# Kernel tuning notes

Hardware: AMD Instinct MI355X
Metric: run time of the kernel (lower is better)

## Reference

```python
"""Hybrid diffusion / flow-matching backbone: interleaved short-gated-conv and bidirectional S5 layers over latent tokens, with an un-noised context prefix sharing the trunk weights.

Inputs:  x (BATCH, SEQ, D_MODEL) latent tokens in raster order of a grid of width GRID_W,
         c (BATCH, D_MODEL) conditioning vector, ctx (BATCH, CTX_LEN, D_MODEL) context tokens,
         c_ctx (D_MODEL,) learned modulation vector for context tokens, plus per-layer parameters.
Output:  latent stream (BATCH, SEQ, D_MODEL).
Layer i uses mixer (i mod 2): 0 = short gated conv (LFM2 style, axial on the latent grid), 1 = bidirectional S5.
Each layer: x <- LayerNorm(alpha * x + gate * Mixer(x * (1 + scale) + shift)) (DeepNorm post-norm, adaLN modulation).
"""
import math
import jax, jax.numpy as jnp
from jax import lax

D_MODEL = 1024
BATCH = 2
SEQ = 16384
DEPTH = 2

GRID_W = 64
CTX_LEN = 256
N_MIXERS = 2
EXPAND = 2
E_CONV = EXPAND * D_MODEL
CONV_W = 3
E_SSM = EXPAND * D_MODEL
SSM_GROUP = 16
N_GROUPS = E_SSM // SSM_GROUP
SSM_STATE = 64
SCAN_CHUNK = 128
LN_EPS = 1e-5
DN_ALPHA = (2 * DEPTH) ** 0.25
DN_BETA = (8 * DEPTH) ** -0.25
N_CONV_LAYERS = (DEPTH + 1) // 2
N_SSM_LAYERS = DEPTH // 2


def _layernorm(x, g, b):
    xf = x.astype(jnp.float32)
    mu = jnp.mean(xf, axis=-1, keepdims=True)
    var = jnp.mean(jnp.square(xf - mu), axis=-1, keepdims=True)
    return ((xf - mu) * lax.rsqrt(var + LN_EPS) * g.astype(jnp.float32) + b.astype(jnp.float32)).astype(x.dtype)


def _ada(cvec, w, b):
    m = jax.nn.silu(cvec) @ w + b
    shift, scale, gate = jnp.split(m, 3, axis=-1)
    return shift[..., None, :], scale[..., None, :], gate[..., None, :]


def _shift_conv(u, w, axis):
    n = u.shape[axis]
    pad = [(0, 0)] * u.ndim
    pad[axis] = (1, 1)
    up = jnp.pad(u, pad)
    sl = lambda k: lax.slice_in_dim(up, k, k + n, axis=axis)
    return sl(0) * w[0] + sl(1) * w[1] + sl(2) * w[2]


def _conv_grid(u, w):
    bsz, L, E = u.shape
    rows = L // GRID_W
    half = E // 2
    ug = u.reshape(bsz, rows, GRID_W, E)
    yh = _shift_conv(ug[..., :half], w[:, :half], axis=2)
    yv = _shift_conv(ug[..., half:], w[:, half:], axis=1)
    return jnp.concatenate([yh, yv], axis=-1).reshape(bsz, L, E)


def _conv_mixer(h, w_in, w_conv, w_out, grid):
    bg, cg, v, z = jnp.split(h @ w_in, 4, axis=-1)
    u = cg * v
    yc = _conv_grid(u, w_conv) if grid else _shift_conv(u, w_conv, axis=1)
    return (bg * yc * jax.nn.silu(z)) @ w_out


def _zoh(lam_re, lam_im, log_step, b_re, b_im):
    dt = jnp.exp(log_step)[:, None]
    mag = jnp.exp(lam_re * dt)
    ar = mag * jnp.cos(lam_im * dt)
    ai = mag * jnp.sin(lam_im * dt)
    qr, qi = ar - 1.0, ai
    den = lam_re * lam_re + lam_im * lam_im
    fr = (qr * lam_re + qi * lam_im) / den
    fi = (qi * lam_re - qr * lam_im) / den
    bbr = fr[..., None] * b_re - fi[..., None] * b_im
    bbi = fr[..., None] * b_im + fi[..., None] * b_re
    return ar, ai, bbr, bbi


def _binop(e1, e2):
    a1r, a1i, b1r, b1i = e1
    a2r, a2i, b2r, b2i = e2
    return (a2r * a1r - a2i * a1i,
            a2r * a1i + a2i * a1r,
            a2r * b1r - a2i * b1i + b2r,
            a2r * b1i + a2i * b1r + b2i)


def _s5_scan(u, h0r, h0i, ar, ai, bbr, bbi, c_re, c_im, with_output):
    bsz, L, _ = u.shape
    n_blk = L // SCAN_CHUNK
    ub = u.reshape(bsz, n_blk, SCAN_CHUNK, N_GROUPS, SSM_GROUP).transpose(1, 0, 2, 3, 4)

    def step(carry, u_blk):
        hr, hi = carry
        bur = jnp.einsum('btgp,gnp->btgn', u_blk, bbr)
        bui = jnp.einsum('btgp,gnp->btgn', u_blk, bbi)
        bur = bur.at[:, 0].add(ar * hr - ai * hi)
        bui = bui.at[:, 0].add(ar * hi + ai * hr)
        a_r = jnp.broadcast_to(ar, bur.shape)
        a_i = jnp.broadcast_to(ai, bur.shape)
        _, _, sr, si = lax.associative_scan(_binop, (a_r, a_i, bur, bui), axis=1)
        new = (sr[:, -1], si[:, -1])
        if with_output:
            y = jnp.einsum('btgn,gpn->btgp', sr, c_re) - jnp.einsum('btgn,gpn->btgp', si, c_im)
            return new, y
        return new, None

    h_final, ys = lax.scan(step, (h0r, h0i), ub)
    if with_output:
        ys = ys.transpose(1, 0, 2, 3, 4).reshape(bsz, L, E_SSM)
    return ys, h_final


def _glu_gate_out(y, z, w_glu, b_glu, w_out):
    g = jax.nn.gelu(y)
    g = g * jax.nn.sigmoid(g @ w_glu + b_glu)
    return (g * jax.nn.silu(z)) @ w_out


def _s5_mixer(h_lat, h_ctx, w_in, lam_re, lam_im, log_step, b_re, b_im, c_re, c_im, d,
              w_glu, b_glu, w_out, ctx_out):
    u_l, z_l = jnp.split(h_lat @ w_in, 2, axis=-1)
    pc = h_ctx @ w_in
    u_c = pc[..., :E_SSM]
    y_l = d * u_l
    y_c = d * u_c if ctx_out else None
    for r in range(2):
        ar, ai, bbr, bbi = _zoh(lam_re[r], lam_im[r], log_step[r], b_re[r], b_im[r])
        seq = (lambda t: t[:, ::-1]) if r == 1 else (lambda t: t)
        dtype = jnp.result_type(u_c.dtype, bbr.dtype)
        h0 = jnp.zeros((u_c.shape[0], N_GROUPS, SSM_STATE), dtype)
        yc, hc = _s5_scan(seq(u_c), h0, h0, ar, ai, bbr, bbi, c_re[r], c_im[r], ctx_out)
        yl, _ = _s5_scan(seq(u_l), hc[0], hc[1], ar, ai, bbr, bbi, c_re[r], c_im[r], True)
        y_l = y_l + seq(yl)
        if ctx_out:
            y_c = y_c + seq(yc)
    out_l = _glu_gate_out(y_l, z_l, w_glu, b_glu, w_out)
    out_c = _glu_gate_out(y_c, pc[..., E_SSM:], w_glu, b_glu, w_out) if ctx_out else None
    return out_l, out_c


def setup_inputs(seed: int = 0) -> dict:
    key = jax.random.key(seed)
    ks = jax.random.split(key, 24)
    f32 = jnp.float32
    nrm = lambda k, shape, s: jax.random.normal(k, shape, f32) * s
    nA, nB = N_CONV_LAYERS, N_SSM_LAYERS
    G, N, P = N_GROUPS, SSM_STATE, SSM_GROUP
    return {
        "x": nrm(ks[0], (BATCH, SEQ, D_MODEL), 1.0),
        "c": nrm(ks[1], (BATCH, D_MODEL), 1.0),
        "ctx": nrm(ks[2], (BATCH, CTX_LEN, D_MODEL), 1.0),
        "c_ctx": nrm(ks[3], (D_MODEL,), 1.0),
        "ada_w": nrm(ks[4], (DEPTH, D_MODEL, 3 * D_MODEL), D_MODEL ** -0.5),
        "ada_b": nrm(ks[5], (DEPTH, 3 * D_MODEL), 0.02),
        "ln_g": 1.0 + nrm(ks[6], (DEPTH, D_MODEL), 0.02),
        "ln_b": nrm(ks[7], (DEPTH, D_MODEL), 0.02),
        "conv_w_in": nrm(ks[8], (nA, D_MODEL, 4 * E_CONV), D_MODEL ** -0.5),
        "conv_w": nrm(ks[9], (nA, CONV_W, E_CONV), CONV_W ** -0.5),
        "conv_w_out": nrm(ks[10], (nA, E_CONV, D_MODEL), DN_BETA * E_CONV ** -0.5),
        "ssm_w_in": nrm(ks[11], (nB, D_MODEL, 2 * E_SSM), D_MODEL ** -0.5),
        "ssm_lam_re": -0.5 * jnp.exp(nrm(ks[12], (nB, 2, G, N), 0.05)),
        "ssm_lam_im": jnp.pi * jnp.arange(N, dtype=f32) + nrm(ks[13], (nB, 2, G, N), 0.05),
        "ssm_log_step": jax.random.uniform(ks[14], (nB, 2, G), f32, math.log(1e-3), math.log(1e-1)),
        "ssm_b_re": nrm(ks[15], (nB, 2, G, N, P), (2 * P) ** -0.5),
        "ssm_b_im": nrm(ks[16], (nB, 2, G, N, P), (2 * P) ** -0.5),
        "ssm_c_re": nrm(ks[17], (nB, 2, G, P, N), N ** -0.5),
        "ssm_c_im": nrm(ks[18], (nB, 2, G, P, N), N ** -0.5),
        "ssm_d": nrm(ks[19], (nB, E_SSM), 1.0),
        "ssm_w_glu": nrm(ks[20], (nB, E_SSM, E_SSM), E_SSM ** -0.5),
        "ssm_b_glu": nrm(ks[21], (nB, E_SSM), 0.02),
        "ssm_w_out": nrm(ks[22], (nB, E_SSM, D_MODEL), DN_BETA * E_SSM ** -0.5),
    }


def reference(x, c, ctx, c_ctx, ada_w, ada_b, ln_g, ln_b, conv_w_in, conv_w, conv_w_out,
              ssm_w_in, ssm_lam_re, ssm_lam_im, ssm_log_step, ssm_b_re, ssm_b_im,
              ssm_c_re, ssm_c_im, ssm_d, ssm_w_glu, ssm_b_glu, ssm_w_out):
    for i in range(DEPTH):
        last = i == DEPTH - 1
        is_conv = (i % N_MIXERS) == 0
        j = i // N_MIXERS
        need_ctx_out = not last
        need_ctx_in = need_ctx_out or not is_conv
        sh, sc, gt = _ada(c, ada_w[i], ada_b[i])
        hx = x * (1.0 + sc) + sh
        if need_ctx_in:
            sh_c, sc_c, gt_c = _ada(c_ctx, ada_w[i], ada_b[i])
            hc = ctx * (1.0 + sc_c) + sh_c
        if is_conv:
            fx = _conv_mixer(hx, conv_w_in[j], conv_w[j], conv_w_out[j], True)
            fc = _conv_mixer(hc, conv_w_in[j], conv_w[j], conv_w_out[j], False) if need_ctx_out else None
        else:
            fx, fc = _s5_mixer(hx, hc, ssm_w_in[j], ssm_lam_re[j], ssm_lam_im[j], ssm_log_step[j],
                               ssm_b_re[j], ssm_b_im[j], ssm_c_re[j], ssm_c_im[j], ssm_d[j],
                               ssm_w_glu[j], ssm_b_glu[j], ssm_w_out[j], need_ctx_out)
        x = _layernorm(DN_ALPHA * x + gt * fx, ln_g[i], ln_b[i])
        if need_ctx_out:
            ctx = _layernorm(DN_ALPHA * ctx + gt_c * fc, ln_g[i], ln_b[i])
    return x
```

## Files before the change

kernel.hip:

```cpp
#include <hip/hip_runtime.h>
#include <cstdio>
#include <cstdint>

#ifndef MK_N_LAUNCHES
#define MK_N_LAUNCHES 1
#endif
#ifndef NAIVE_MASK
#define NAIVE_MASK 0
#endif

#define GAS __attribute__((address_space(1)))
#define LAS __attribute__((address_space(3)))
typedef unsigned short bf16;
typedef short bf16x8 __attribute__((ext_vector_type(8)));
typedef float f32x4 __attribute__((ext_vector_type(4)));
typedef float f32x2 __attribute__((ext_vector_type(2)));
typedef unsigned u32x4 __attribute__((ext_vector_type(4)));
typedef unsigned u32x2 __attribute__((ext_vector_type(2)));

constexpr int D = 1024, NBATCH = 2, SEQ = 16384, CTXL = 256, GRIDW = 64, EW = 2048, NG = 128, NST = 64, PG = 16;
constexpr int RL = NBATCH * SEQ;
constexpr int RC = NBATCH * CTXL;
constexpr int RT = RL + RC;
constexpr int TCH = 64;
constexpr int TP = TCH * PG;
constexpr int XLD = TP + 4 * NST;
constexpr int NCHB = SEQ / TCH;
constexpr int NCOL = NBATCH * NCHB;
constexpr int PSTR = 2 * TCH * PG;
constexpr int KRG = PG * PSTR;
constexpr float LN_EPS = 1e-5f;
constexpr float DN_ALPHA = 1.41421356237f;

constexpr size_t MiB = 1u << 20;
constexpr size_t WS_CTL = 0, CTL_ZERO_BYTES = 1 * MiB;
constexpr size_t WS_MOD = 1 * MiB;
constexpr size_t WS_ZA = 1 * MiB + 256 * 1024;
constexpr size_t WS_BBG = 2 * MiB;
constexpr size_t WS_WG = 6 * MiB, WS_W5 = 14 * MiB, WS_W3 = 18 * MiB;
constexpr size_t WS_KR = 26 * MiB;
constexpr size_t WS_M4 = 34 * MiB;
constexpr size_t WS_HX = 98 * MiB;
constexpr size_t WS_X = 163 * MiB;
constexpr size_t WS_A2 = 163 * MiB;
constexpr size_t WS_SZ = 195 * MiB;
constexpr size_t WS_M2 = 323 * MiB;
constexpr size_t WS_G = 323 * MiB;
constexpr size_t WS_S = 387 * MiB;
constexpr size_t WS_HXV = 387 * MiB;
constexpr size_t WS_UCTX = 452 * MiB;
constexpr size_t WS_W1 = 454 * MiB, WS_W2 = 470 * MiB;
constexpr size_t WS_Y1C = 474 * MiB;
constexpr size_t WS_A4 = 34 * MiB;
constexpr size_t WS_END = 476 * MiB;
constexpr size_t HXPLANE = (size_t)RT * 128;
constexpr size_t A4PLANE = (size_t)RL * 128;
constexpr size_t GPLANE = (size_t)RL * 32;
constexpr size_t XPLANE = (size_t)NCOL * XLD * 2;
static_assert(WS_X + (size_t)NG * XPLANE <= WS_M2 && WS_A2 + 32 * HXPLANE <= WS_M2, "map");
static_assert(WS_HX + 16 * HXPLANE <= WS_X && WS_HXV + 16 * HXPLANE <= WS_UCTX + 2 * MiB && WS_S + (size_t)NG * NCOL * 256 * 4 <= WS_UCTX, "map");
static_assert(WS_G + (size_t)NG * GPLANE <= WS_UCTX && WS_SZ + (size_t)RL * 2048 * 2 <= WS_G && WS_A4 + 32 * A4PLANE <= WS_X, "map");
static_assert(WS_M4 + (size_t)NG * TP * 256 * 2 <= WS_HX && WS_KR + (size_t)NG * KRG * 2 <= WS_M4 && WS_M2 + (size_t)NG * 256 * TP * 2 <= WS_S, "map");
constexpr int CW_BAR = 4096;

constexpr int RING_BYTES = 131072;
constexpr int XL_OFF = RING_BYTES;
constexpr int XL_BYTES = 130 * 128;
constexpr int MISC_OFF = XL_OFF + XL_BYTES;
constexpr int LDS_BYTES = MISC_OFF + 128;

#define RLX_AGENT __ATOMIC_RELAXED, __HIP_MEMORY_SCOPE_AGENT
#define LDS_WAIT() asm volatile("s_waitcnt lgkmcnt(0)" ::: "memory")
#define VM_WAIT() asm volatile("s_waitcnt vmcnt(0)" ::: "memory")
__host__ __device__ __forceinline__ unsigned f2bf(float f) { unsigned u = __builtin_bit_cast(unsigned, f); return (u + 0x7fffu + ((u >> 16) & 1u)) >> 16; }
__host__ __device__ __forceinline__ unsigned pk2(float lo, float hi) { return f2bf(lo) | (f2bf(hi) << 16); }
__host__ __device__ __forceinline__ float bf2f(unsigned b) { return __builtin_bit_cast(float, (b & 0xffffu) << 16); }
__device__ __forceinline__ float sigmoidf_(float x) { return 1.0f / (1.0f + __expf(-x)); }
__device__ __forceinline__ float siluf_(float x) { return x * sigmoidf_(x); }
__device__ __forceinline__ float gelu_tanh(float x) { return x * sigmoidf_(1.5957691216f * (x + 0.044715f * x * x * x)); }
__device__ __forceinline__ float wave_sum(float v) {
#pragma unroll
    for (int o = 1; o < 64; o <<= 1) v += __shfl_xor(v, o);
    return v;
}

#define XB_TMO      128
#define XB_XCNT(j)  (256  + 64 * (j))
#define XB_XSUB(j)  (1280 + 64 * (j))
#define XB_XGEN(j)  (2304 + 64 * (j))
#define XB_TOP      3328
#define XB_TOPGEN   3392
#define XCD_BAR_WORDS 3456
#define XB_SPIN_CAP (1u << 20)
__device__ __forceinline__ unsigned xb_ld(unsigned* p)              { return __hip_atomic_load(p, __ATOMIC_RELAXED, __HIP_MEMORY_SCOPE_AGENT); }
__device__ __forceinline__ unsigned xb_add(unsigned* p, unsigned v) { return __hip_atomic_fetch_add(p, v, __ATOMIC_RELAXED, __HIP_MEMORY_SCOPE_AGENT); }
__device__ __forceinline__ unsigned xb_xcc_id() { return (unsigned)__builtin_amdgcn_s_getreg((3 << 11) | 20) & 0xFu; }
#define XB_SPIN(cond, bar) do { unsigned _sp = 0; while (cond) { __builtin_amdgcn_s_sleep(1); \
    if ((++_sp & 255u) == 0u) { if (xb_ld(&(bar)[XB_TMO])) break; if (_sp > XB_SPIN_CAP) { atomicAdd(&(bar)[XB_TMO], 1u); break; } } } } while (0)
struct XcdBarrier { unsigned* bar; unsigned x; volatile LAS unsigned* st; };
__device__ __forceinline__ XcdBarrier xcd_barrier_post(unsigned* bar, volatile LAS unsigned* st) {
    XcdBarrier b; b.bar = bar; b.x = xb_xcc_id(); b.st = st;
    if (threadIdx.x == 0) (void)xb_add(&bar[XB_XCNT(b.x)], 1u);
    return b;
}
__device__ __forceinline__ void xcd_barrier_complete(unsigned* bar, unsigned x, unsigned& nloc, unsigned& nx) {
    const unsigned G = gridDim.x * gridDim.y * gridDim.z;
    unsigned sum, cnt, mine, sp = 0u;
    for (;;) {
        sum = 0u; cnt = 0u; mine = 0u;
#pragma unroll
        for (unsigned j = 0; j < 16; ++j) { const unsigned c = xb_ld(&bar[XB_XCNT(j)]); sum += c; cnt += (c > 0u) ? 1u : 0u; mine = (j == x) ? c : mine; }
        if (sum == G) break;
        __builtin_amdgcn_s_sleep(1);
        if ((++sp & 255u) == 0u) { if (xb_ld(&bar[XB_TMO])) break; if (sp > XB_SPIN_CAP) { atomicAdd(&bar[XB_TMO], 1u); break; } }
    }
    nloc = mine > 0u ? mine : 1u; nx = cnt > 0u ? cnt : 1u;
}
__device__ __forceinline__ void xcd_barrier(const XcdBarrier& b) {
    asm volatile("s_waitcnt vmcnt(0)" ::: "memory");
    __syncthreads();
    if (threadIdx.x == 0) {
        unsigned* bar = b.bar;
        __builtin_amdgcn_s_waitcnt(0);
        unsigned nloc = b.st[0], nx = b.st[1];
        if (nloc == 0u) { xcd_barrier_complete(bar, b.x, nloc, nx); b.st[0] = nloc; b.st[1] = nx; }
        const unsigned old = xb_add(&bar[XB_XSUB(b.x)], 1u);
        const unsigned gen = old / nloc;
        if (old + 1u == (gen + 1u) * nloc) {
            __builtin_amdgcn_fence(__ATOMIC_RELEASE, "agent");
            asm volatile("s_waitcnt vmcnt(0)" ::: "memory");
            const unsigned og = xb_add(&bar[XB_TOP], 1u);
            const unsigned tg = og / nx;
            if (og + 1u == (tg + 1u) * nx) xb_add(&bar[XB_TOPGEN], 1u);
            else XB_SPIN(xb_ld(&bar[XB_TOPGEN]) == tg, bar);
            __builtin_amdgcn_fence(__ATOMIC_ACQUIRE, "agent");
            xb_add(&bar[XB_XGEN(b.x)], 1u);
            asm volatile("s_waitcnt vmcnt(0)" ::: "memory");
        } else {
            XB_SPIN(xb_ld(&bar[XB_XGEN(b.x)]) == gen, bar);
            __builtin_amdgcn_fence(__ATOMIC_ACQUIRE, "agent");
            asm volatile("s_waitcnt vmcnt(0)" ::: "memory");
        }
    }
    __syncthreads();
}

struct Args {
    const float* in[23];
    float* out; unsigned char* ws;
    int ph_lo, ph_hi;
};
enum { I_X = 0, I_C, I_CTX, I_CCTX, I_ADAW, I_ADAB, I_LNG, I_LNB, I_CWIN, I_CW, I_CWOUT, I_SWIN, I_LRE, I_LIM, I_LSTEP, I_BRE, I_BIM, I_CRE, I_CIM, I_SD, I_WGLU, I_BGLU, I_SWOUT };

namespace g8 {
constexpr int BM = 256, BK = 64, HALF = 128, HTB = HALF * BK * 2, NXCD = 8, WGM = 8;
__host__ __device__ __forceinline__ int lds_byte(int r, int c) { const int st = (r >> 4) * 2 + (c >> 5), rr = r & 15, cc = c & 31, ob = rr * 64 + cc * 2; return st * 1024 + (ob ^ (((ob >> 9) & 1) << 5)); }
__host__ __device__ __forceinline__ void stage_rc(int b, int& R, int& C) { const int st = b / 1024, sb = b % 1024, swz = sb ^ (((sb >> 9) & 1) << 5); R = (st >> 1) * 16 + swz / 64; C = (st & 1) * 32 + (swz % 64) / 2; }
__host__ __device__ __forceinline__ int perm32(int rho) { const int n = rho >> 4, i = rho & 15; return 8 * (i >> 2) + 4 * n + (i & 3); }

struct Unit { int pm, pn, g; };
__host__ __device__ __forceinline__ int xcd_remap(int L, int nwg) { const int q = nwg / NXCD, r = nwg % NXCD, xcd = L % NXCD, off = L / NXCD; return (xcd < r ? xcd * (q + 1) : r * (q + 1) + (xcd - r) * q) + off; }
__host__ __device__ __forceinline__ bool order_mn(int L, int nM, int nN, Unit& u) {
    const int nwg = nM * nN; if (L >= nwg) return false;
// ... 427 lines not shown
            const float dt = expf(F.in[I_LSTEP][rr * NG + g]);
            const float lre = F.in[I_LRE][(rr * NG + g) * 64 + n], lim = F.in[I_LIM][(rr * NG + g) * 64 + n];
            const float mag = expf(lre * dt); float sn, cs; sincosf(lim * dt, &sn, &cs);
            const float ar = mag * cs, ai = mag * sn, qr = ar - 1.0f, qi = ai, den = lre * lre + lim * lim;
            Av[(rr * 64 + n) * 2] = ar; Av[(rr * 64 + n) * 2 + 1] = ai;
            Fv[(rr * 64 + n) * 2] = (qr * lre + qi * lim) / den; Fv[(rr * 64 + n) * 2 + 1] = (qi * lre - qr * lim) / den;
            if (rr == r) { const float magT = expf(lre * dt * (float)TCH); float snT, csT; sincosf(lim * dt * (float)TCH, &snT, &csT);
                float* za = (float*)(F.ws + WS_ZA) + ((size_t)(r * NG + g) * 64 + n) * 4; za[0] = ar; za[1] = ai; za[2] = magT * csT; za[3] = magT * snT; } }
        __syncthreads();
        for (int e = tid; e < 2 * 64 * 16; e += 512) { const int rr = e >> 10, n = (e >> 4) & 63, q = e & 15;
            const float bre = F.in[I_BRE][((size_t)(rr * NG + g) * 64 + n) * 16 + q], bim = F.in[I_BIM][((size_t)(rr * NG + g) * 64 + n) * 16 + q];
            const float fr_ = Fv[(rr * 64 + n) * 2], fi_ = Fv[(rr * 64 + n) * 2 + 1];
            const float bbr = fr_ * bre - fi_ * bim, bbi = fr_ * bim + fi_ * bre;
            BBs[e * 2] = bbr; BBs[e * 2 + 1] = bbi;
            if (rr == r) { float* bg = (float*)(F.ws + WS_BBG) + (((size_t)(r * NG + g) * 64 + n) * 16 + q) * 2; bg[0] = bbr; bg[1] = bbi; }
            const int p = (e >> 6) & 15, nn = e & 63;
            Cs[((rr * 16 + p) * 65 + nn) * 2] = F.in[I_CRE][((size_t)(rr * NG + g) * 16 + p) * 64 + nn];
            Cs[((rr * 16 + p) * 65 + nn) * 2 + 1] = F.in[I_CIM][((size_t)(rr * NG + g) * 16 + p) * 64 + nn]; }
        { const float dt = expf(F.in[I_LSTEP][r * NG + g]);
          for (int e = tid; e < 64 * 65; e += 512) { const int n = e / 65, ee = e % 65;
            const float lre = F.in[I_LRE][(r * NG + g) * 64 + n], lim = F.in[I_LIM][(r * NG + g) * 64 + n];
            const float mg = expf(lre * dt * (float)ee); float sn, cs; sincosf(lim * dt * (float)ee, &sn, &cs);
            PW[e * 2] = mg * cs; PW[e * 2 + 1] = mg * sn; } }
        __syncthreads();
        { bf16* M2g = (bf16*)(F.ws + WS_M2) + (size_t)g * 256 * TP;
          const int k = tid * 2, s = k >> 4, q = k & 15, e = r ? s : (TCH - 1 - s);
          for (int j = 0; j < 128; ++j) { const int cc = j >> 6, n = j & 63;
            const float pr = PW[(n * 65 + e) * 2], pi = PW[(n * 65 + e) * 2 + 1];
            const float b0r = BBs[((r * 64 + n) * 16 + q) * 2], b0i = BBs[((r * 64 + n) * 16 + q) * 2 + 1], b1r = BBs[((r * 64 + n) * 16 + q + 1) * 2], b1i = BBs[((r * 64 + n) * 16 + q + 1) * 2 + 1];
            const float v0 = cc ? (pr * b0i + pi * b0r) : (pr * b0r - pi * b0i), v1 = cc ? (pr * b1i + pi * b1r) : (pr * b1r - pi * b1i);
            *(unsigned*)(M2g + (size_t)(r * 128 + j) * TP + k) = pk2(v0, v1); } }
        { bf16* M4g = (bf16*)(F.ws + WS_M4) + (size_t)g * TP * 256;
          const int jj = (tid & 63) * 2, cc = jj >> 6, n = jj & 63;
          for (int row = tid >> 6; row < TP; row += 8) { const int t = row >> 4, p = row & 15, e = r ? (TCH - t) : (t + 1);
            float v[2];
#pragma unroll
            for (int i = 0; i < 2; ++i) { const float cr = Cs[((r * 16 + p) * 65 + n + i) * 2], ci = Cs[((r * 16 + p) * 65 + n + i) * 2 + 1], pr = PW[((n + i) * 65 + e) * 2], pi = PW[((n + i) * 65 + e) * 2 + 1];
                v[i] = cc ? -(cr * pi + ci * pr) : (cr * pr - ci * pi); }
            *(unsigned*)(M4g + (size_t)row * 256 + r * 128 + jj) = pk2(v[0], v[1]); } }
        { bf16* KRg = (bf16*)(F.ws + WS_KR) + (size_t)g * KRG;
          const int el = tid >> 6, p = (tid >> 2) & 15, qb = tid & 3;
          for (int jx = el; jx < TCH; jx += 8) {
            int j, e; if (r == 0) { j = jx; e = TCH - 1 - jx; } else { if (jx == 0) continue; j = TCH - 1 + jx; e = jx; }
            float a4[4] = {0.f, 0.f, 0.f, 0.f};
            for (int n = 0; n < 64; ++n) { const float cr = Cs[((r * 16 + p) * 65 + n) * 2], ci = Cs[((r * 16 + p) * 65 + n) * 2 + 1], pr = PW[(n * 65 + e) * 2], pi = PW[(n * 65 + e) * 2 + 1];
                const float wr_ = cr * pr - ci * pi, wi_ = cr * pi + ci * pr;
#pragma unroll
                for (int q = 0; q < 4; ++q) a4[q] += wr_ * BBs[((r * 64 + n) * 16 + qb * 4 + q) * 2] - wi_ * BBs[((r * 64 + n) * 16 + qb * 4 + q) * 2 + 1]; }
            if (r == 0 && e == 0) {
                for (int n = 0; n < 64; ++n) { const float cr = Cs[((16 + p) * 65 + n) * 2], ci = Cs[((16 + p) * 65 + n) * 2 + 1];
#pragma unroll
                    for (int q = 0; q < 4; ++q) a4[q] += cr * BBs[((64 + n) * 16 + qb * 4 + q) * 2] - ci * BBs[((64 + n) * 16 + qb * 4 + q) * 2 + 1]; }
#pragma unroll
                for (int q = 0; q < 4; ++q) if (qb * 4 + q == p) a4[q] += F.in[I_SD][g * 16 + p]; }
            u32x2 w; w.x = pk2(a4[0], a4[1]); w.y = pk2(a4[2], a4[3]);
            *(u32x2*)(KRg + (size_t)p * PSTR + j * 16 + qb * 4) = w; }
          if (r == 1 && tid < 64) { const int p2 = tid >> 2, q4 = tid & 3; *(u32x2*)(KRg + (size_t)p2 * PSTR + (2 * TCH - 1) * 16 + q4 * 4) = (u32x2){0u, 0u}; } }
    }
    __syncthreads();
    {   LAS float* sc = fl;
        for (int e = tid; e < 3 * D; e += 512) { const int rho = e >> 10, k = e & 1023; const float v = rho < 2 ? F.in[I_C][rho * D + k] : F.in[I_CCTX][k]; sc[e] = siluf_(v); }
        __syncthreads();
        LAS float* red = fl + 3 * D;
        for (int item = F.bid; item < 2 * 96; item += F.G) {
            const int layer = item / 96, n0 = (item % 96) * 32, kk = tid >> 5, nn = tid & 31;
            const float* w = F.in[I_ADAW] + (size_t)layer * D * 3072 + n0 + nn;
            float s0 = 0.f, s1 = 0.f, s2 = 0.f;
            for (int k = kk; k < D; k += 16) { const float wv = w[(size_t)k * 3072]; s0 += sc[k] * wv; s1 += sc[D + k] * wv; s2 += sc[2 * D + k] * wv; }
            red[(kk * 32 + nn) * 3] = s0; red[(kk * 32 + nn) * 3 + 1] = s1; red[(kk * 32 + nn) * 3 + 2] = s2;
            __syncthreads();
            if (tid < 96) { const int rho = tid >> 5, n = tid & 31; float s = 0.f;
                for (int k2 = 0; k2 < 16; ++k2) s += red[(k2 * 32 + n) * 3 + rho];
                ((float*)(F.ws + WS_MOD))[(layer * 3 + rho) * 3072 + n0 + n] = s + F.in[I_ADAB][layer * 3072 + n0 + n]; }
            __syncthreads();
        }
    }
    __syncthreads();
    {   LAS float* scr = (LAS float*)(F.lds + F.wave * 16384);
        const int gw = F.bid * 8 + F.wave, NGW = F.G * 8;
        constexpr int I1 = (1024 / 64) * (8192 / 32), I2 = (2048 / 64) * (1024 / 32), I3 = (1024 / 64) * (4096 / 32), I4 = (2048 / 64) * (2048 / 32), I5 = (2048 / 64) * (1024 / 32);
        for (int it = gw; it < I1 + I2 + I3 + I4 + I5; it += NGW) {
            int rI = it;
            if (rI < I1) { transpose_item(F.in[I_CWIN], 1024, 8192, (bf16*)(F.ws + WS_W1), scr, rI, F.lane, RowW1()); continue; } rI -= I1;
            if (rI < I2) { transpose_item(F.in[I_CWOUT], 2048, 1024, (bf16*)(F.ws + WS_W2), scr, rI, F.lane, RowId()); continue; } rI -= I2;
            if (rI < I3) { transpose_item(F.in[I_SWIN], 1024, 4096, (bf16*)(F.ws + WS_W3), scr, rI, F.lane, RowId()); continue; } rI -= I3;
            if (rI < I4) { transpose_item(F.in[I_WGLU], 2048, 2048, (bf16*)(F.ws + WS_WG), scr, rI, F.lane, RowId()); continue; } rI -= I4;
            transpose_item(F.in[I_SWOUT], 2048, 1024, (bf16*)(F.ws + WS_W5), scr, rI, F.lane, RowId());
        }
    }
}

__device__ __forceinline__ void store_row_blk64(char* base, size_t row, int lane, const f32x4 (&v)[4]) {
#pragma unroll
    for (int j = 0; j < 4; ++j) { const int kb = 4 * j + (lane >> 4), col = 4 * (lane & 15);
        u32x2 w; w.x = pk2(v[j][0], v[j][1]); w.y = pk2(v[j][2], v[j][3]);
        *(u32x2*)(base + (size_t)kb * HXPLANE + row * 128 + col * 2) = w; }
}
__device__ __forceinline__ void phase_mod0(Frame& F) {
    const int gw = F.bid * 8 + F.wave, NGW = F.G * 8; const float* mod = (const float*)(F.ws + WS_MOD);
    for (int row = gw; row < RT; row += NGW) {
        const bool isctx = row >= RL; const int rho = isctx ? 2 : row / SEQ;
        const float* src = isctx ? F.in[I_CTX] + (size_t)(row - RL) * D : F.in[I_X] + (size_t)row * D;
        f32x4 v[4];
#pragma unroll
        for (int j = 0; j < 4; ++j) { const int idx = 256 * j + 4 * F.lane; const f32x4 xv = *(const f32x4*)(src + idx);
            const f32x4 sh = *(const f32x4*)(mod + rho * 3072 + idx), sc = *(const f32x4*)(mod + rho * 3072 + 1024 + idx);
            v[j] = xv * (1.0f + sc) + sh; }
        store_row_blk64((char*)F.ws + WS_HX, (size_t)row, F.lane, v);
        if (!isctx) { const int b = row / SEQ, t = row % SEQ; store_row_blk64((char*)F.ws + WS_HXV, (size_t)b * SEQ + (size_t)(t % GRIDW) * 256 + t / GRIDW, F.lane, v); }
    }
}
__device__ __forceinline__ void ln_row(f32x4 (&v)[4], const float* g, const float* b, int lane) {
    float s = 0.f;
#pragma unroll
    for (int j = 0; j < 4; ++j) s += (v[j][0] + v[j][1]) + (v[j][2] + v[j][3]);
    const float mean = wave_sum(s) * (1.f / D); float s2 = 0.f;
#pragma unroll
    for (int j = 0; j < 4; ++j) { v[j] = v[j] - mean; s2 += (v[j][0] * v[j][0] + v[j][1] * v[j][1]) + (v[j][2] * v[j][2] + v[j][3] * v[j][3]); }
    const float rstd = 1.0f / sqrtf(wave_sum(s2) * (1.f / D) + LN_EPS);
#pragma unroll
    for (int j = 0; j < 4; ++j) { const int idx = 256 * j + 4 * lane; v[j] = v[j] * rstd * *(const f32x4*)(g + idx) + *(const f32x4*)(b + idx); }
}
__device__ __forceinline__ void phase_ln_mod1(Frame& F) {
    const int gw = F.bid * 8 + F.wave, NGW = F.G * 8; const float* mod = (const float*)(F.ws + WS_MOD) + 3 * 3072;
    for (int row = gw; row < RT; row += NGW) {
        const bool isctx = row >= RL; const int rho = isctx ? 2 : row / SEQ;
        float* src = isctx ? (float*)(F.ws + WS_Y1C) + (size_t)(row - RL) * D : F.out + (size_t)row * D;
        f32x4 v[4];
#pragma unroll
        for (int j = 0; j < 4; ++j) v[j] = *(const f32x4*)(src + 256 * j + 4 * F.lane);
        ln_row(v, F.in[I_LNG], F.in[I_LNB], F.lane);
        if (!isctx) {
#pragma unroll
            for (int j = 0; j < 4; ++j) *(f32x4*)(src + 256 * j + 4 * F.lane) = v[j]; }
#pragma unroll
        for (int j = 0; j < 4; ++j) { const int idx = 256 * j + 4 * F.lane;
            const f32x4 sh = *(const f32x4*)(mod + rho * 3072 + idx), sc = *(const f32x4*)(mod + rho * 3072 + 1024 + idx);
            v[j] = v[j] * (1.0f + sc) + sh; }
        store_row_blk64((char*)F.ws + WS_HX, (size_t)row, F.lane, v);
    }
}
__device__ __forceinline__ void phase_ln_out(Frame& F) {
    const int gw = F.bid * 8 + F.wave, NGW = F.G * 8;
    for (int row = gw; row < RL; row += NGW) {
        float* src = F.out + (size_t)row * D;
        f32x4 v[4];
#pragma unroll
        for (int j = 0; j < 4; ++j) v[j] = *(const f32x4*)(src + 256 * j + 4 * F.lane);
        ln_row(v, F.in[I_LNG] + D, F.in[I_LNB] + D, F.lane);
#pragma unroll
        for (int j = 0; j < 4; ++j) *(f32x4*)(src + 256 * j + 4 * F.lane) = v[j];
    }
}
__device__ __forceinline__ void phase_scan(Frame& F) {
    const int gw = F.bid * 8 + F.wave, NGW = F.G * 8, n = F.lane;
    for (int item = gw; item < NG * NBATCH * 2; item += NGW) {
        const int g = item >> 2, b = (item >> 1) & 1, r = item & 1;
        const f32x4 za = *(const f32x4*)((const float*)(F.ws + WS_ZA) + ((size_t)(r * NG + g) * 64 + n) * 4);
        const float ar = za[0], ai = za[1], aTr = za[2], aTi = za[3];
        f32x4 bb[8];
        { const f32x4* bp = (const f32x4*)((const float*)(F.ws + WS_BBG) + ((size_t)(r * NG + g) * 64 + n) * 32);
#pragma unroll
          for (int i = 0; i < 8; ++i) bb[i] = bp[i]; }
        float hr = 0.f, hi = 0.f;
        const char* uc = (const char*)F.ws + WS_UCTX + (size_t)g * (RC * 32) + (size_t)b * CTXL * 32;
        for (int s = 0; s < CTXL; ++s) { const int t = r ? (CTXL - 1 - s) : s;
            const u32x4 u0 = *(const u32x4*)(uc + t * 32), u1 = *(const u32x4*)(uc + t * 32 + 16);
            float sr = 0.f, si = 0.f;
#pragma unroll
            for (int i = 0; i < 8; ++i) { const unsigned w = i < 4 ? u0[i] : u1[i - 4]; const float ua = bf2f(w), ub = bf2f(w >> 16);
                sr += bb[i][0] * ua + bb[i][2] * ub; si += bb[i][1] * ua + bb[i][3] * ub; }
            const float nr = ar * hr - ai * hi + sr, ni = ar * hi + ai * hr + si; hr = nr; hi = ni; }
        const float* Sg = (const float*)(F.ws + WS_S) + (size_t)g * NCOL * 256 + r * 128 + n;
        bf16* Xg = (bf16*)(F.ws + WS_X + (size_t)g * XPLANE) + TP + r * 128 + n;
        for (int s = 0; s < NCHB; ++s) { const int col = b * NCHB + (r ? (NCHB - 1 - s) : s);
            const float s_re = Sg[(size_t)col * 256], s_im = Sg[(size_t)col * 256 + 64];
            Xg[(size_t)col * XLD] = (bf16)f2bf(hr); Xg[(size_t)col * XLD + 64] = (bf16)f2bf(hi);
            const float nr = aTr * hr - aTi * hi + s_re, ni = aTr * hi + aTi * hr + s_im; hr = nr; hi = ni; }
    }
}

constexpr int N_PHASES = 13;
template <class P> __device__ __forceinline__ void run_gemm(Frame& F, const P& p, int bit) {
    if ((NAIVE_MASK >> bit) & 1) g8::gemm_phase_naive<P>(F.lds, p, F.G, F.bid); else g8::gemm_phase<P>(F.lds, p, F.G, F.bid);
}
__global__ void __launch_bounds__(512, 2) mk_fwd(Args args) {
    extern __shared__ __attribute__((aligned(16))) unsigned char lds_raw[];
    Frame F;
    F.lds = (LAS unsigned char*)lds_raw;
    F.tid = threadIdx.x; F.lane = F.tid & 63; F.wave = __builtin_amdgcn_readfirstlane(F.tid >> 6); F.G = gridDim.x; F.bid = blockIdx.x;
#pragma unroll
    for (int i = 0; i < 23; ++i) F.in[i] = args.in[i];
    F.out = args.out; F.ws = args.ws;
    volatile LAS unsigned* MISC = (volatile LAS unsigned*)(F.lds + MISC_OFF);
    if (F.tid < 32) MISC[F.tid] = 0u;
    __syncthreads();
    XcdBarrier bar; bar.bar = (unsigned*)(F.ws + WS_CTL) + CW_BAR; bar.x = 0; bar.st = nullptr;
    if (MK_N_LAUNCHES == 1) bar = xcd_barrier_post((unsigned*)(F.ws + WS_CTL) + CW_BAR, MISC + 8);
    const int lo = args.ph_lo, hi = args.ph_hi;
#define IN(k) (lo <= (k) && (k) < hi)
#define SEAM(k) do { if (IN(k) && IN((k) + 1)) xcd_barrier(bar); } while (0)
    unsigned char* ws = F.ws; const float* mod = (const float*)(ws + WS_MOD);
    if (IN(0)) { phase_prep(F); } SEAM(0);
    if (IN(1)) { phase_mod0(F); } SEAM(1);
    if (IN(2)) { g8::ProbG1 p{(const char*)ws + WS_HX, (const char*)ws + WS_HXV, (const char*)ws + WS_W1, F.in[I_CW], (char*)ws + WS_A2}; run_gemm(F, p, 0); } SEAM(2);
    if (IN(3)) { g8::ProbG2 p{(const char*)ws + WS_A2, (const char*)ws + WS_W2, F.in[I_X], F.in[I_CTX], mod, F.out, (float*)(ws + WS_Y1C)}; run_gemm(F, p, 1); } SEAM(3);
    if (IN(4)) { phase_ln_mod1(F); } SEAM(4);
    if (IN(5)) { g8::ProbG3 p{(const char*)ws + WS_HX, (const char*)ws + WS_W3, (char*)ws + WS_X, (char*)ws + WS_UCTX, (char*)ws + WS_SZ, 0}; run_gemm(F, p, 2); } SEAM(5);
    if (IN(6)) { g8::ProbS p{(const char*)ws + WS_X, (const char*)ws + WS_M2, (float*)(ws + WS_S)}; run_gemm(F, p, 3); } SEAM(6);
    if (IN(7)) { phase_scan(F); } SEAM(7);
    if (IN(8)) { g8::ProbY p{(const char*)ws + WS_X, (const char*)ws + WS_KR, (const char*)ws + WS_M4, (char*)ws + WS_G}; run_gemm(F, p, 4); } SEAM(8);
    if (IN(9)) { g8::ProbG3 p{(const char*)ws + WS_HX, (const char*)ws + WS_W3, (char*)ws + WS_X, (char*)ws + WS_UCTX, (char*)ws + WS_SZ, 1}; run_gemm(F, p, 5); } SEAM(9);
    if (IN(10)) { g8::ProbG4 p{(const char*)ws + WS_G, (const char*)ws + WS_WG, (const char*)ws + WS_SZ, F.in[I_BGLU], (char*)ws + WS_A4}; run_gemm(F, p, 6); } SEAM(10);
    if (IN(11)) { g8::ProbG5 p{(const char*)ws + WS_A4, (const char*)ws + WS_W5, mod, F.out}; run_gemm(F, p, 7); } SEAM(11);
    if (IN(12)) { phase_ln_out(F); }
#undef IN
#undef SEAM
}

extern "C" void kernel_launch(void* const* d_in, const int* in_sizes, int n_in, void* d_out, int out_size, void* d_ws, size_t ws_size, hipStream_t stream) {
    static int grid = 0;
    if (grid == 0) {
        if (n_in != 23 || in_sizes[0] != RL * D || out_size != RL * D || ws_size < WS_END) { fprintf(stderr, "kernel_launch: unexpected shapes (n_in %d, in0 %d, out %d, ws %zu); nothing launched\n", n_in, n_in > 0 ? in_sizes[0] : -1, out_size, ws_size); grid = -1; return; }
        int dev = 0, cus = 0, per_cu = 0;
        if (hipGetDevice(&dev) != hipSuccess || hipDeviceGetAttribute(&cus, hipDeviceAttributeMultiprocessorCount, dev) != hipSuccess) { grid = -1; return; }
        if (hipFuncSetAttribute((const void*)mk_fwd, hipFuncAttributeMaxDynamicSharedMemorySize, LDS_BYTES) != hipSuccess) { fprintf(stderr, "kernel_launch: hipFuncSetAttribute failed\n"); grid = -1; return; }
        if (hipOccupancyMaxActiveBlocksPerMultiprocessor(&per_cu, (const void*)mk_fwd, 512, LDS_BYTES) != hipSuccess || per_cu < 1) { fprintf(stderr, "kernel_launch: occupancy query says %d\n", per_cu); per_cu = 1; }
        (void)hipGetLastError();
        grid = cus * 1;
        if (per_cu < 1) grid = -1;
    }
    if (grid < 0) return;
    (void)hipMemsetAsync((char*)d_ws + WS_CTL, 0, CTL_ZERO_BYTES, stream);
    Args a{};
    for (int i = 0; i < 23; ++i) a.in[i] = (const float*)d_in[i];
    a.out = (float*)d_out; a.ws = (unsigned char*)d_ws;
    if (MK_N_LAUNCHES == 1) {
        a.ph_lo = 0; a.ph_hi = N_PHASES;
        void* kargs[] = {&a};
        hipError_t e = hipLaunchCooperativeKernel((const void*)mk_fwd, dim3(grid), dim3(512), kargs, LDS_BYTES, stream);
        if (e != hipSuccess) fprintf(stderr, "kernel_launch: cooperative launch failed: %s (grid %d)\n", hipGetErrorString(e), grid);
    } else {
        for (int ph = 0; ph < N_PHASES; ++ph) { a.ph_lo = ph; a.ph_hi = ph + 1; hipLaunchKernelGGL(mk_fwd, dim3(grid), dim3(512), LDS_BYTES, stream, a); }
    }
}
```

Baseline: 2.062 ms.

## Parallelize S5 carry scan across four waves per item with LDS combine

The sequential chunk-carry scan is split so each of four waves processes a quarter of the context prefix and a quarter of the chunk columns. Partial states are combined through LDS using powers of the decay (aT^64 via repeated squaring). One block now handles two items, where before each wave did one item serially. This shortens the long serial dependency chain in the scan phase. The cost is extra block-wide barriers, more register use for 64 prefetched values, and added work from the combine. It also adds a compile-time probe macro that repeats a phase, disabled by default.

```diff
diff --git a/kernel.hip b/kernel.hip
--- a/kernel.hip
+++ b/kernel.hip
@@ -9,6 +9,10 @@
 #define NAIVE_MASK 0
 #endif
 
+#ifndef PROBE_REP_PHASE
+#define PROBE_REP_PHASE -1
+#define PROBE_REP_N 0
+#endif
 #define GAS __attribute__((address_space(1)))
 #define LAS __attribute__((address_space(3)))
 typedef unsigned short bf16;
@@ -742,31 +746,58 @@
         for (int j = 0; j < 4; ++j) *(f32x4*)(src + 256 * j + 4 * F.lane) = v[j];
     }
 }
+__device__ __forceinline__ void cmul_acc(float& hr, float& hi, float ar, float ai, float sr, float si) { const float nr = ar * hr - ai * hi + sr, ni = ar * hi + ai * hr + si; hr = nr; hi = ni; }
 __device__ __forceinline__ void phase_scan(Frame& F) {
-    const int gw = F.bid * 8 + F.wave, NGW = F.G * 8, n = F.lane;
-    for (int item = gw; item < NG * NBATCH * 2; item += NGW) {
-        const int g = item >> 2, b = (item >> 1) & 1, r = item & 1;
+    const int n = F.lane, wq = F.wave & 3, ih = F.wave >> 2;
+    LAS float* ex = (LAS float*)F.lds;
+    for (int pair = F.bid; pair < NG * NBATCH; pair += F.G) {
+        const int item = pair * 2 + ih, g = item >> 2, b = (item >> 1) & 1, r = item & 1;
         const f32x4 za = *(const f32x4*)((const float*)(F.ws + WS_ZA) + ((size_t)(r * NG + g) * 64 + n) * 4);
         const float ar = za[0], ai = za[1], aTr = za[2], aTi = za[3];
-        f32x4 bb[8];
-        { const f32x4* bp = (const f32x4*)((const float*)(F.ws + WS_BBG) + ((size_t)(r * NG + g) * 64 + n) * 32);
-#pragma unroll
-          for (int i = 0; i < 8; ++i) bb[i] = bp[i]; }
         float hr = 0.f, hi = 0.f;
-        const char* uc = (const char*)F.ws + WS_UCTX + (size_t)g * (RC * 32) + (size_t)b * CTXL * 32;
-        for (int s = 0; s < CTXL; ++s) { const int t = r ? (CTXL - 1 - s) : s;
-            const u32x4 u0 = *(const u32x4*)(uc + t * 32), u1 = *(const u32x4*)(uc + t * 32 + 16);
-            float sr = 0.f, si = 0.f;
-#pragma unroll
-            for (int i = 0; i < 8; ++i) { const unsigned w = i < 4 ? u0[i] : u1[i - 4]; const float ua = bf2f(w), ub = bf2f(w >> 16);
-                sr += bb[i][0] * ua + bb[i][2] * ub; si += bb[i][1] * ua + bb[i][3] * ub; }
-            const float nr = ar * hr - ai * hi + sr, ni = ar * hi + ai * hr + si; hr = nr; hi = ni; }
+        {   f32x4 bb[8];
+            const f32x4* bp = (const f32x4*)((const float*)(F.ws + WS_BBG) + ((size_t)(r * NG + g) * 64 + n) * 32);
+#pragma unroll
+            for (int i = 0; i < 8; ++i) bb[i] = bp[i];
+            const char* uc = (const char*)F.ws + WS_UCTX + (size_t)g * (RC * 32) + (size_t)b * CTXL * 32;
+            for (int s0 = 0; s0 < 64; s0 += 8) {
+                u32x4 u0[8], u1[8];
+#pragma unroll
+                for (int i = 0; i < 8; ++i) { const int s = 64 * wq + s0 + i, t = r ? (CTXL - 1 - s) : s; u0[i] = *(const u32x4*)(uc + t * 32); u1[i] = *(const u32x4*)(uc + t * 32 + 16); }
+#pragma unroll
+                for (int i = 0; i < 8; ++i) { float sr = 0.f, si = 0.f;
+#pragma unroll
+                    for (int q = 0; q < 8; ++q) { const unsigned w = q < 4 ? u0[i][q] : u1[i][q - 4]; const float ua = bf2f(w), ub = bf2f(w >> 16);
+                        sr += bb[q][0] * ua + bb[q][2] * ub; si += bb[q][1] * ua + bb[q][3] * ub; }
+                    cmul_acc(hr, hi, ar, ai, sr, si); } }
+        }
+        for (int k = wq; k < 3; ++k) cmul_acc(hr, hi, aTr, aTi, 0.f, 0.f);
+        __syncthreads();
+        ex[((ih * 4 + wq) * 64 + n) * 2] = hr; ex[((ih * 4 + wq) * 64 + n) * 2 + 1] = hi;
+        __syncthreads();
+        float h0r = 0.f, h0i = 0.f;
+#pragma unroll
+        for (int k = 0; k < 4; ++k) { h0r += ex[((ih * 4 + k) * 64 + n) * 2]; h0i += ex[((ih * 4 + k) * 64 + n) * 2 + 1]; }
         const float* Sg = (const float*)(F.ws + WS_S) + (size_t)g * NCOL * 256 + r * 128 + n;
         bf16* Xg = (bf16*)(F.ws + WS_X + (size_t)g * XPLANE) + TP + r * 128 + n;
-        for (int s = 0; s < NCHB; ++s) { const int col = b * NCHB + (r ? (NCHB - 1 - s) : s);
-            const float s_re = Sg[(size_t)col * 256], s_im = Sg[(size_t)col * 256 + 64];
+        float sre[64], sim[64];
+#pragma unroll
+        for (int i = 0; i < 64; ++i) { const int sp = 64 * wq + i, col = b * NCHB + (r ? (NCHB - 1 - sp) : sp); sre[i] = Sg[(size_t)col * 256]; sim[i] = Sg[(size_t)col * 256 + 64]; }
+        float er = 0.f, ei = 0.f;
+#pragma unroll
+        for (int i = 0; i < 64; ++i) cmul_acc(er, ei, aTr, aTi, sre[i], sim[i]);
+        float qr = aTr, qi = aTi;
+#pragma unroll
+        for (int k = 0; k < 6; ++k) { const float nr = qr * qr - qi * qi, ni = 2.f * qr * qi; qr = nr; qi = ni; }
+        __syncthreads();
+        ex[((ih * 4 + wq) * 64 + n) * 2] = er; ex[((ih * 4 + wq) * 64 + n) * 2 + 1] = ei;
+        __syncthreads();
+        hr = h0r; hi = h0i;
+        for (int k = 0; k < wq; ++k) cmul_acc(hr, hi, qr, qi, ex[((ih * 4 + k) * 64 + n) * 2], ex[((ih * 4 + k) * 64 + n) * 2 + 1]);
+#pragma unroll
+        for (int i = 0; i < 64; ++i) { const int sp = 64 * wq + i, col = b * NCHB + (r ? (NCHB - 1 - sp) : sp);
             Xg[(size_t)col * XLD] = (bf16)f2bf(hr); Xg[(size_t)col * XLD + 64] = (bf16)f2bf(hi);
-            const float nr = aTr * hr - aTi * hi + s_re, ni = aTr * hi + aTi * hr + s_im; hr = nr; hi = ni; }
+            cmul_acc(hr, hi, aTr, aTi, sre[i], sim[i]); }
     }
 }
 
@@ -789,21 +820,22 @@
     if (MK_N_LAUNCHES == 1) bar = xcd_barrier_post((unsigned*)(F.ws + WS_CTL) + CW_BAR, MISC + 8);
     const int lo = args.ph_lo, hi = args.ph_hi;
 #define IN(k) (lo <= (k) && (k) < hi)
+#define REP(k) for (int rep_ = 0; rep_ < 1 + ((k) == PROBE_REP_PHASE ? PROBE_REP_N : 0); ++rep_)
 #define SEAM(k) do { if (IN(k) && IN((k) + 1)) xcd_barrier(bar); } while (0)
     unsigned char* ws = F.ws; const float* mod = (const float*)(ws + WS_MOD);
-    if (IN(0)) { phase_prep(F); } SEAM(0);
-    if (IN(1)) { phase_mod0(F); } SEAM(1);
-    if (IN(2)) { g8::ProbG1 p{(const char*)ws + WS_HX, (const char*)ws + WS_HXV, (const char*)ws + WS_W1, F.in[I_CW], (char*)ws + WS_A2}; run_gemm(F, p, 0); } SEAM(2);
-    if (IN(3)) { g8::ProbG2 p{(const char*)ws + WS_A2, (const char*)ws + WS_W2, F.in[I_X], F.in[I_CTX], mod, F.out, (float*)(ws + WS_Y1C)}; run_gemm(F, p, 1); } SEAM(3);
-    if (IN(4)) { phase_ln_mod1(F); } SEAM(4);
-    if (IN(5)) { g8::ProbG3 p{(const char*)ws + WS_HX, (const char*)ws + WS_W3, (char*)ws + WS_X, (char*)ws + WS_UCTX, (char*)ws + WS_SZ, 0}; run_gemm(F, p, 2); } SEAM(5);
-    if (IN(6)) { g8::ProbS p{(const char*)ws + WS_X, (const char*)ws + WS_M2, (float*)(ws + WS_S)}; run_gemm(F, p, 3); } SEAM(6);
-    if (IN(7)) { phase_scan(F); } SEAM(7);
-    if (IN(8)) { g8::ProbY p{(const char*)ws + WS_X, (const char*)ws + WS_KR, (const char*)ws + WS_M4, (char*)ws + WS_G}; run_gemm(F, p, 4); } SEAM(8);
-    if (IN(9)) { g8::ProbG3 p{(const char*)ws + WS_HX, (const char*)ws + WS_W3, (char*)ws + WS_X, (char*)ws + WS_UCTX, (char*)ws + WS_SZ, 1}; run_gemm(F, p, 5); } SEAM(9);
-    if (IN(10)) { g8::ProbG4 p{(const char*)ws + WS_G, (const char*)ws + WS_WG, (const char*)ws + WS_SZ, F.in[I_BGLU], (char*)ws + WS_A4}; run_gemm(F, p, 6); } SEAM(10);
-    if (IN(11)) { g8::ProbG5 p{(const char*)ws + WS_A4, (const char*)ws + WS_W5, mod, F.out}; run_gemm(F, p, 7); } SEAM(11);
-    if (IN(12)) { phase_ln_out(F); }
+    if (IN(0)) REP(0) { phase_prep(F); } SEAM(0);
+    if (IN(1)) REP(1) { phase_mod0(F); } SEAM(1);
+    if (IN(2)) REP(2) { g8::ProbG1 p{(const char*)ws + WS_HX, (const char*)ws + WS_HXV, (const char*)ws + WS_W1, F.in[I_CW], (char*)ws + WS_A2}; run_gemm(F, p, 0); } SEAM(2);
+    if (IN(3)) REP(3) { g8::ProbG2 p{(const char*)ws + WS_A2, (const char*)ws + WS_W2, F.in[I_X], F.in[I_CTX], mod, F.out, (float*)(ws + WS_Y1C)}; run_gemm(F, p, 1); } SEAM(3);
+    if (IN(4)) REP(4) { phase_ln_mod1(F); } SEAM(4);
+    if (IN(5)) REP(5) { g8::ProbG3 p{(const char*)ws + WS_HX, (const char*)ws + WS_W3, (char*)ws + WS_X, (char*)ws + WS_UCTX, (char*)ws + WS_SZ, 0}; run_gemm(F, p, 2); } SEAM(5);
+    if (IN(6)) REP(6) { g8::ProbS p{(const char*)ws + WS_X, (const char*)ws + WS_M2, (float*)(ws + WS_S)}; run_gemm(F, p, 3); } SEAM(6);
+    if (IN(7)) REP(7) { phase_scan(F); } SEAM(7);
+    if (IN(8)) REP(8) { g8::ProbY p{(const char*)ws + WS_X, (const char*)ws + WS_KR, (const char*)ws + WS_M4, (char*)ws + WS_G}; run_gemm(F, p, 4); } SEAM(8);
+    if (IN(9)) REP(9) { g8::ProbG3 p{(const char*)ws + WS_HX, (const char*)ws + WS_W3, (char*)ws + WS_X, (char*)ws + WS_UCTX, (char*)ws + WS_SZ, 1}; run_gemm(F, p, 5); } SEAM(9);
+    if (IN(10)) REP(10) { g8::ProbG4 p{(const char*)ws + WS_G, (const char*)ws + WS_WG, (const char*)ws + WS_SZ, F.in[I_BGLU], (char*)ws + WS_A4}; run_gemm(F, p, 6); } SEAM(10);
+    if (IN(11)) REP(11) { g8::ProbG5 p{(const char*)ws + WS_A4, (const char*)ws + WS_W5, mod, F.out}; run_gemm(F, p, 7); } SEAM(11);
+    if (IN(12)) REP(12) { phase_ln_out(F); }
 #undef IN
 #undef SEAM
 }
```

Measured after the change: 1.972 ms. 1.05x faster.
